# Optimization experiments

Hardware: AMD Instinct MI355X
Metric: run time of the kernel (lower is better)

## Reference

```python
"""Hybrid bidirectional encoder trunk (2 layers) applied to two request groups with shared weights.

Per layer (sandwich RMSNorm around every sub-layer, post-norm output added to the residual):
  1. half-step SwiGLU FFN (macaron, residual weight 1/2)
  2. parallel token mixers on one normalised input, from ONE combined input projection:
     A) Conformer convolution module (GLU -> centred depthwise conv w=31 -> LayerNorm -> swish -> pointwise)
     B) bidirectional multi-scale retention (chunkwise recurrent, forward + backward scans with separate decays)
     branches merged by per-channel sigmoid gates computed from the input, then one output projection
  3. cross-attention (4 heads) into 256 memory tokens
  4. half-step SwiGLU FFN (macaron, residual weight 1/2)

Inputs:  x_prompt (BATCH, SEQ, D_MODEL), x_sample (DEC_BATCH, DEC_SEQ, D_MODEL),
         mem_prompt (BATCH, 256, D_MODEL), mem_sample (DEC_BATCH, 256, D_MODEL), weights stacked over DEPTH.
Outputs: (y_prompt (BATCH, SEQ, D_MODEL), y_sample (DEC_BATCH, DEC_SEQ, D_MODEL)).
"""
import jax, jax.numpy as jnp
from jax import lax

D_MODEL = 1024
BATCH = 8
SEQ = 4096
DEPTH = 2
DEC_BATCH = 1
DEC_SEQ = 16384

N_MEM = 256
D_FF = 2816
CONV_DIM = 512
CONV_WIDTH = 31
RET_HEADS = 8
RET_HEAD_DIM = 64
RET_DIM = RET_HEADS * RET_HEAD_DIM
RET_CHUNK = 128
XATTN_HEADS = 4
XATTN_HEAD_DIM = D_MODEL // XATTN_HEADS
ROPE_BASE = 10000.0
NORM_EPS = 1e-6
N_NORMS = 8
IN_COLS = 2 * CONV_DIM + 4 * RET_DIM + 2 * D_MODEL


def rmsnorm(x, g):
    xf = x.astype(jnp.float32)
    y = xf * lax.rsqrt(jnp.mean(xf * xf, axis=-1, keepdims=True) + NORM_EPS)
    return (y * g.astype(jnp.float32)).astype(x.dtype)


def swiglu_ffn(h, w_gu, w_down):
    gate, up = jnp.split(h @ w_gu, 2, axis=-1)
    return (jax.nn.silu(gate) * up) @ w_down


def rotary(x):
    s, dh = x.shape[1], x.shape[-1]
    half = dh // 2
    inv_freq = ROPE_BASE ** (-jnp.arange(half, dtype=jnp.float32) / half)
    ang = jnp.arange(s, dtype=jnp.float32)[:, None] * inv_freq[None, :]
    cos = jnp.cos(ang)[None, :, None, :]
    sin = jnp.sin(ang)[None, :, None, :]
    xf = x.astype(jnp.float32)
    x1, x2 = xf[..., :half], xf[..., half:]
    return jnp.concatenate([x1 * cos - x2 * sin, x1 * sin + x2 * cos], axis=-1)


def retention_direction(q, k, v, decay_param, include_diag):
    b, s, h, dh = q.shape
    c = RET_CHUNK
    n = s // c
    qc = q.reshape(b, n, c, h, dh)
    kc = k.reshape(b, n, c, h, dh)
    vc = v.reshape(b, n, c, h, dh)
    log_gamma = -jnp.exp(decay_param.astype(jnp.float32))
    pos = jnp.arange(c, dtype=jnp.float32)
    rel = pos[:, None] - pos[None, :]
    mask = (rel >= 0) if include_diag else (rel > 0)
    intra_decay = jnp.where(mask[None], jnp.exp(log_gamma[:, None, None] * jnp.where(mask, rel, 0.0)[None]), 0.0)
    scores = jnp.einsum('bnihd,bnjhd->bnhij', qc, kc) * intra_decay[None, None]
    intra = jnp.einsum('bnhij,bnjhd->bnihd', scores, vc)
    k_dec = jnp.exp(log_gamma[None, :] * (c - 1.0 - pos)[:, None])
    chunk_kv = jnp.einsum('bnjhd,bnjhe->nbhde', kc * k_dec[None, None, :, :, None], vc)
    chunk_decay = jnp.exp(log_gamma * c)[None, :, None, None]

    def step(state, kv):
        return state * chunk_decay + kv, state

    _, prev = lax.scan(step, jnp.zeros((b, h, dh, dh), jnp.float32), chunk_kv)
    q_dec = jnp.exp(log_gamma[None, :] * (pos + 1.0)[:, None])
    cross = jnp.einsum('bnihd,nbhde->bnihe', qc * q_dec[None, None, :, :, None], prev)
    return (intra + cross).reshape(b, s, h, dh)


def retention_branch(q, k, v, g, decay_fwd, decay_bwd, gn_g, w_out):
    b, s, _ = q.shape
    shp = (b, s, RET_HEADS, RET_HEAD_DIM)
    qr = rotary(q.reshape(shp))
    kr = rotary(k.reshape(shp)) * (RET_HEAD_DIM ** -0.5)
    vf = v.reshape(shp).astype(jnp.float32)
    fwd = retention_direction(qr, kr, vf, decay_fwd, True)
    bwd = jnp.flip(retention_direction(jnp.flip(qr, 1), jnp.flip(kr, 1), jnp.flip(vf, 1), decay_bwd, False), 1)
    y = fwd + bwd
    mu = jnp.mean(y, axis=-1, keepdims=True)
    var = jnp.mean(jnp.square(y - mu), axis=-1, keepdims=True)
    y = (y - mu) * lax.rsqrt(var + NORM_EPS) * gn_g.astype(jnp.float32).reshape(RET_HEADS, RET_HEAD_DIM)
    y = y.reshape(b, s, RET_DIM).astype(q.dtype)
    return (jax.nn.silu(g) * y) @ w_out


def conformer_conv_branch(a, dw_w, dw_b, ln_g, ln_b, w_pw):
    val, gate = jnp.split(a, 2, axis=-1)
    u = val * jax.nn.sigmoid(gate)
    pad = CONV_WIDTH // 2
    u = lax.conv_general_dilated(u, dw_w[:, None, :].astype(u.dtype), window_strides=(1,), padding=[(pad, pad)],
                                 dimension_numbers=('NWC', 'WIO', 'NWC'), feature_group_count=CONV_DIM) + dw_b
    uf = u.astype(jnp.float32)
    mu = jnp.mean(uf, axis=-1, keepdims=True)
    var = jnp.mean(jnp.square(uf - mu), axis=-1, keepdims=True)
    uf = (uf - mu) * lax.rsqrt(var + NORM_EPS) * ln_g.astype(jnp.float32) + ln_b.astype(jnp.float32)
    return jax.nn.silu(uf).astype(a.dtype) @ w_pw


def memory_cross_attention(h, mem, mem_g, w_q, w_kv, w_o):
    b, s, _ = h.shape
    m = mem.shape[1]
    q = (h @ w_q).reshape(b, s, XATTN_HEADS, XATTN_HEAD_DIM)
    kv = (rmsnorm(mem, mem_g) @ w_kv).reshape(b, m, 2, XATTN_HEADS, XATTN_HEAD_DIM)
    k, v = kv[:, :, 0], kv[:, :, 1]
    logits = jnp.einsum('bshd,bmhd->bhsm', q.astype(jnp.float32), k.astype(jnp.float32)) * (XATTN_HEAD_DIM ** -0.5)
    p = jax.nn.softmax(logits, axis=-1).astype(v.dtype)
    o = jnp.einsum('bhsm,bmhd->bshd', p, v).reshape(b, s, D_MODEL)
    return o @ w_o


def trunk(x, mem, norm_g, ffn1_w_gu, ffn1_w_down, w_in, conv_dw_w, conv_dw_b, conv_ln_g, conv_ln_b, conv_w_pw,
          ret_decay_fwd, ret_decay_bwd, ret_gn_g, ret_w_out, gate_b, w_mix_out, mem_norm_g,
          xattn_w_q, xattn_w_kv, xattn_w_o, ffn2_w_gu, ffn2_w_down):
    splits = [2 * CONV_DIM, 2 * CONV_DIM + RET_DIM, 2 * CONV_DIM + 2 * RET_DIM,
              2 * CONV_DIM + 3 * RET_DIM, 2 * CONV_DIM + 4 * RET_DIM]
    for l in range(DEPTH):
        f = swiglu_ffn(rmsnorm(x, norm_g[l, 0]), ffn1_w_gu[l], ffn1_w_down[l])
        x = x + 0.5 * rmsnorm(f, norm_g[l, 1])
        h = rmsnorm(x, norm_g[l, 2])
        proj = h @ w_in[l]
        conv_in, q, k, v, g, gate_logits = jnp.split(proj, splits, axis=-1)
        conv_out = conformer_conv_branch(conv_in, conv_dw_w[l], conv_dw_b[l], conv_ln_g[l], conv_ln_b[l], conv_w_pw[l])
        ret_out = retention_branch(q, k, v, g, ret_decay_fwd[l], ret_decay_bwd[l], ret_gn_g[l], ret_w_out[l])
        gate_conv, gate_ret = jnp.split(jax.nn.sigmoid(gate_logits + gate_b[l]), 2, axis=-1)
        mixed = (gate_conv * conv_out + gate_ret * ret_out) @ w_mix_out[l]
        x = x + rmsnorm(mixed, norm_g[l, 3])
        a = memory_cross_attention(rmsnorm(x, norm_g[l, 4]), mem, mem_norm_g[l], xattn_w_q[l], xattn_w_kv[l], xattn_w_o[l])
        x = x + rmsnorm(a, norm_g[l, 5])
        f = swiglu_ffn(rmsnorm(x, norm_g[l, 6]), ffn2_w_gu[l], ffn2_w_down[l])
        x = x + 0.5 * rmsnorm(f, norm_g[l, 7])
    return x


def setup_inputs(seed: int = 0) -> dict:
    key = jax.random.key(seed)
    ks = jax.random.split(key, 32)

    def w(k, shape, fan_in):
        return jax.random.normal(k, shape, jnp.float32) * (fan_in ** -0.5)

    def gain(k, shape):
        return 1.0 + 0.05 * jax.random.normal(k, shape, jnp.float32)

    def small(k, shape):
        return 0.02 * jax.random.normal(k, shape, jnp.float32)

    decay_base = jnp.log(-jnp.log1p(-(2.0 ** (-5.0 - jnp.arange(RET_HEADS, dtype=jnp.float32)))))
    return {
        'x_prompt': jax.random.normal(ks[0], (BATCH, SEQ, D_MODEL), jnp.float32),
        'x_sample': jax.random.normal(ks[1], (DEC_BATCH, DEC_SEQ, D_MODEL), jnp.float32),
        'mem_prompt': jax.random.normal(ks[2], (BATCH, N_MEM, D_MODEL), jnp.float32),
        'mem_sample': jax.random.normal(ks[3], (DEC_BATCH, N_MEM, D_MODEL), jnp.float32),
        'norm_g': gain(ks[4], (DEPTH, N_NORMS, D_MODEL)),
        'ffn1_w_gu': w(ks[5], (DEPTH, D_MODEL, 2 * D_FF), D_MODEL),
        'ffn1_w_down': w(ks[6], (DEPTH, D_FF, D_MODEL), D_FF),
        'w_in': w(ks[7], (DEPTH, D_MODEL, IN_COLS), D_MODEL),
        'conv_dw_w': w(ks[8], (DEPTH, CONV_WIDTH, CONV_DIM), CONV_WIDTH),
        'conv_dw_b': small(ks[9], (DEPTH, CONV_DIM)),
        'conv_ln_g': gain(ks[10], (DEPTH, CONV_DIM)),
        'conv_ln_b': small(ks[11], (DEPTH, CONV_DIM)),
        'conv_w_pw': w(ks[12], (DEPTH, CONV_DIM, D_MODEL), CONV_DIM),
        'ret_decay_fwd': decay_base[None, :] + 0.1 * jax.random.normal(ks[13], (DEPTH, RET_HEADS), jnp.float32),
        'ret_decay_bwd': decay_base[None, :] + 0.1 * jax.random.normal(ks[14], (DEPTH, RET_HEADS), jnp.float32),
        'ret_gn_g': gain(ks[15], (DEPTH, RET_DIM)),
        'ret_w_out': w(ks[16], (DEPTH, RET_DIM, D_MODEL), RET_DIM),
        'gate_b': small(ks[17], (DEPTH, 2 * D_MODEL)),
        'w_mix_out': w(ks[18], (DEPTH, D_MODEL, D_MODEL), D_MODEL),
        'mem_norm_g': gain(ks[19], (DEPTH, D_MODEL)),
        'xattn_w_q': w(ks[20], (DEPTH, D_MODEL, D_MODEL), D_MODEL),
        'xattn_w_kv': w(ks[21], (DEPTH, D_MODEL, 2 * D_MODEL), D_MODEL),
        'xattn_w_o': w(ks[22], (DEPTH, D_MODEL, D_MODEL), D_MODEL),
        'ffn2_w_gu': w(ks[23], (DEPTH, D_MODEL, 2 * D_FF), D_MODEL),
        'ffn2_w_down': w(ks[24], (DEPTH, D_FF, D_MODEL), D_FF),
    }


def reference(x_prompt, x_sample, mem_prompt, mem_sample, norm_g, ffn1_w_gu, ffn1_w_down, w_in,
              conv_dw_w, conv_dw_b, conv_ln_g, conv_ln_b, conv_w_pw, ret_decay_fwd, ret_decay_bwd,
              ret_gn_g, ret_w_out, gate_b, w_mix_out, mem_norm_g, xattn_w_q, xattn_w_kv, xattn_w_o,
              ffn2_w_gu, ffn2_w_down):
    y_prompt = trunk(x_prompt, mem_prompt, norm_g, ffn1_w_gu, ffn1_w_down, w_in, conv_dw_w, conv_dw_b,
                     conv_ln_g, conv_ln_b, conv_w_pw, ret_decay_fwd, ret_decay_bwd, ret_gn_g, ret_w_out,
                     gate_b, w_mix_out, mem_norm_g, xattn_w_q, xattn_w_kv, xattn_w_o, ffn2_w_gu, ffn2_w_down)
    y_sample = trunk(x_sample, mem_sample, norm_g, ffn1_w_gu, ffn1_w_down, w_in, conv_dw_w, conv_dw_b,
                     conv_ln_g, conv_ln_b, conv_w_pw, ret_decay_fwd, ret_decay_bwd, ret_gn_g, ret_w_out,
                     gate_b, w_mix_out, mem_norm_g, xattn_w_q, xattn_w_kv, xattn_w_o, ffn2_w_gu, ffn2_w_down)
    return (y_prompt, y_sample)
```

## Files before the change

### kernel.hip

```cpp
#include <hip/hip_runtime.h>
#include <hip/hip_bf16.h>
#include <hip/hip_cooperative_groups.h>
#include <cstdio>
#include <cmath>
namespace cg = cooperative_groups;

#ifndef PROBE
#define PROBE 0
#endif
#ifndef SINGLE_LAUNCH
#define SINGLE_LAUNCH 1
#endif

#define DEV __device__ __forceinline__
typedef unsigned short bf16_t;
typedef short bf16x8 __attribute__((ext_vector_type(8)));
typedef short bf16x4 __attribute__((ext_vector_type(4)));
typedef float f32x4 __attribute__((ext_vector_type(4)));
typedef unsigned u32x4 __attribute__((ext_vector_type(4)));
typedef unsigned u32x2 __attribute__((ext_vector_type(2)));

constexpr int TG = 16384;
constexpr int NGRP = 3;
constexpr int PC = 5120;
// ... 326 lines not shown
        const float fr = (float)rev;
        rot[idx] = make_float2(__builtin_amdgcn_cosf(fr), __builtin_amdgcn_sinf(fr));
    }
    bf16_t* memn = (bf16_t*)(p.ws + WS_MEMN);
    const int lane = tid0 & 63, gw = bid0 * 8 + (tid0 >> 6), nw = gridDim.x * 8;
    for (int rr = gw; rr < 2 * 2304; rr += nw) {
        const int l = rr / 2304, row = rr - l * 2304;
        const float* src = row < 2048 ? p.in[2] + (size_t)row * 1024 : p.in[3] + (size_t)(row - 2048) * 1024;
        const float* mg = p.in[19] + l * 1024;
        f32x4 x[4]; float ss = 0.f;
#pragma unroll
        for (int i = 0; i < 4; ++i) { x[i] = *(const f32x4*)(src + i * 256 + lane * 4); ss += x[i][0] * x[i][0] + x[i][1] * x[i][1] + x[i][2] * x[i][2] + x[i][3] * x[i][3]; }
        ss = wave_sum(ss);
        const float r = 1.0f / sqrtf(ss * (1.f / 1024.f) + 1e-6f);
#pragma unroll
        for (int i = 0; i < 4; ++i) {
            const f32x4 gg = *(const f32x4*)(mg + i * 256 + lane * 4);
            u32x2 w; w[0] = cvt_pk_bf16(x[i][0] * r * gg[0], x[i][1] * r * gg[1]); w[1] = cvt_pk_bf16(x[i][2] * r * gg[2], x[i][3] * r * gg[3]);
            *(u32x2*)(memn + (size_t)rr * 1024 + i * 256 + lane * 4) = w;
        }
    }
}

DEV void rowwise_phase(const float* __restrict__ Xsrc, float* __restrict__ X, const float* __restrict__ F, const float scale,
                       const float* __restrict__ gpost, const float* __restrict__ gnext, bf16_t* __restrict__ H) {
    const int tid0 = TIDX, bid0 = BIDX;
    const int lane = tid0 & 63, gw = bid0 * 8 + (tid0 >> 6), nw = gridDim.x * 8;
    for (int row = gw; row < TG; row += nw) {
        f32x4 x[4];
#pragma unroll
        for (int i = 0; i < 4; ++i) x[i] = *(const f32x4*)(Xsrc + (size_t)row * 1024 + i * 256 + lane * 4);
        if (F) {
            f32x4 f[4]; float ss = 0.f;
#pragma unroll
            for (int i = 0; i < 4; ++i) { f[i] = *(const f32x4*)(F + (size_t)row * 1024 + i * 256 + lane * 4); ss += f[i][0] * f[i][0] + f[i][1] * f[i][1] + f[i][2] * f[i][2] + f[i][3] * f[i][3]; }
            ss = wave_sum(ss);
            const float r = scale / sqrtf(ss * (1.f / 1024.f) + 1e-6f);
#pragma unroll
            for (int i = 0; i < 4; ++i) { const f32x4 gp = *(const f32x4*)(gpost + i * 256 + lane * 4); x[i] += f[i] * r * gp; }
        }
#pragma unroll
        for (int i = 0; i < 4; ++i) *(f32x4*)(X + (size_t)row * 1024 + i * 256 + lane * 4) = x[i];
        if (gnext) {
            float ss = 0.f;
#pragma unroll
            for (int i = 0; i < 4; ++i) ss += x[i][0] * x[i][0] + x[i][1] * x[i][1] + x[i][2] * x[i][2] + x[i][3] * x[i][3];
            ss = wave_sum(ss);
            const float r = 1.0f / sqrtf(ss * (1.f / 1024.f) + 1e-6f);
#pragma unroll
            for (int i = 0; i < 4; ++i) {
                const f32x4 gg = *(const f32x4*)(gnext + i * 256 + lane * 4);
                u32x2 w; w[0] = cvt_pk_bf16(x[i][0] * r * gg[0], x[i][1] * r * gg[1]); w[1] = cvt_pk_bf16(x[i][2] * r * gg[2], x[i][3] * r * gg[3]);
                *(u32x2*)(H + (size_t)row * 1024 + i * 256 + lane * 4) = w;
            }
        }
    }
}

DEV void conv_phase(const bf16_t* __restrict__ PROJ, bf16_t* __restrict__ CV, const float* __restrict__ dw_w, const float* __restrict__ dw_b,
                    const float* __restrict__ ln_g, const float* __restrict__ ln_b, const int S) {
    bf16_t* us = (bf16_t*)g_lds;
    float* red = (float*)(g_lds + 62 * 512 * 2);
    float* stat = red + 8 * 32 * 2;
    const int tid = TIDX, bid = BIDX, c = tid, wid = tid >> 6, lane = tid & 63;
    float w[31];
#pragma unroll
    for (int k = 0; k < 31; ++k) w[k] = dw_w[k * 512 + c];
    const float bias = dw_b[c], lg = ln_g[c], lb = ln_b[c];
    for (int u = bid; u < TG / 32; u += gridDim.x) {
        const int t0 = u * 32, seq = t0 / S, pos0 = t0 - seq * S;
        __syncthreads();
        const int cg8 = (tid & 63) * 8;
#pragma unroll
        for (int it = 0; it < 8; ++it) {
            const int tt = it * 8 + (tid >> 6);
            if (tt < 62) {
                const int pos = pos0 - 15 + tt;
                u32x4 o = {0u, 0u, 0u, 0u};
                if (pos >= 0 && pos < S) {
                    const bf16_t* pr = PROJ + (size_t)(seq * S + pos) * PC;
                    const u32x4 v = *(const u32x4*)(pr + cg8), gt = *(const u32x4*)(pr + 512 + cg8);
#pragma unroll
                    for (int q = 0; q < 4; ++q) o[q] = cvt_pk_bf16(bflo(v[q]) * sigmoidf_(bflo(gt[q])), bfhi(v[q]) * sigmoidf_(bfhi(gt[q])));
                }
                *(u32x4*)(us + tt * 512 + cg8) = o;
            }
        }
        __syncthreads();
        float acc[32];
#pragma unroll
        for (int seg = 0; seg < 4; ++seg) {
#pragma unroll
            for (int s = 0; s < 8; ++s) acc[seg * 8 + s] = bias;
#pragma unroll
            for (int kk = 0; kk < 38; ++kk) {
                const float uv = bf2f(us[(seg * 8 + kk) * 512 + c]);
#pragma unroll
                for (int s = 0; s < 8; ++s) { const int k = kk - s; if (k >= 0 && k < 31) acc[seg * 8 + s] += w[k] * uv; }
            }
        }
#pragma unroll
        for (int s = 0; s < 32; ++s) {
            const float s1 = wave_sum(acc[s]), s2 = wave_sum(acc[s] * acc[s]);
            if (lane == 0) { red[(wid * 32 + s) * 2] = s1; red[(wid * 32 + s) * 2 + 1] = s2; }
        }
        __syncthreads();
        if (tid < 32) {
            float s1 = 0.f, s2 = 0.f;
#pragma unroll
            for (int q = 0; q < 8; ++q) { s1 += red[(q * 32 + tid) * 2]; s2 += red[(q * 32 + tid) * 2 + 1]; }
            const float mean = s1 * (1.f / 512.f), var = fmaxf(s2 * (1.f / 512.f) - mean * mean, 0.f);
            stat[tid * 2] = mean; stat[tid * 2 + 1] = 1.0f / sqrtf(var + 1e-6f);
        }
        __syncthreads();
#pragma unroll
        for (int s = 0; s < 32; ++s) {
            const float y = (acc[s] - stat[s * 2]) * stat[s * 2 + 1] * lg + lb;
            CV[(size_t)(t0 + s) * 512 + c] = f2bf(siluf_(y));
        }
    }
}

template <int I> DEV float bfel(const u32x4& v) { return (I & 1) ? bfhi(v[I >> 1]) : bflo(v[I >> 1]); }

DEV void r1_phase(const bf16_t* __restrict__ PROJ, const float2* __restrict__ rot, float* __restrict__ KVST,
                  const float* __restrict__ dec_f, const float* __restrict__ dec_b, const int S) {
    bf16_t* vT = (bf16_t*)g_lds; bf16_t* kTf = vT + 64 * 136; bf16_t* kTb = kTf + 64 * 136;
    const int tid = TIDX, bid = BIDX, wid = tid >> 6, lane = tid & 63, fr = lane & 15, fq = lane >> 4;
    const int j = tid >> 2, dq = (tid & 3) * 8;
    for (int unit = bid; unit < (TG / 128) * 8; unit += gridDim.x) {
        const int cidx = unit >> 3, h = unit & 7, t0 = cidx * 128, seq = t0 / S, pos0 = t0 - seq * S;
        const float lgf2 = -expf(dec_f[h]) * 1.4426950408889634f, lgb2 = -expf(dec_b[h]) * 1.4426950408889634f;
        __syncthreads();
        const bf16_t* pr = PROJ + (size_t)(t0 + j) * PC;
        const u32x4 k1 = *(const u32x4*)(pr + C_K + h * 64 + dq), k2 = *(const u32x4*)(pr + C_K + h * 64 + 32 + dq);
        const float2* rp = rot + (size_t)(pos0 + j) * 32 + dq;
        const float df = exp2f(lgf2 * (float)(127 - j)), db = exp2f(lgb2 * (float)j);
#pragma unroll
        for (int i = 0; i < 8; ++i) {
            const float a = (i & 1) ? bfhi(k1[i >> 1]) : bflo(k1[i >> 1]), b = (i & 1) ? bfhi(k2[i >> 1]) : bflo(k2[i >> 1]);
            const float2 cs = rp[i];
            const float r1 = (a * cs.x - b * cs.y) * 0.125f, r2 = (a * cs.y + b * cs.x) * 0.125f;
            kTf[(dq + i) * 136 + j] = f2bf(r1 * df); kTf[(32 + dq + i) * 136 + j] = f2bf(r2 * df);
            kTb[(dq + i) * 136 + j] = f2bf(r1 * db); kTb[(32 + dq + i) * 136 + j] = f2bf(r2 * db);
        }
        {
            const int e0 = (tid & 3) * 16;
            const u32x4 v1 = *(const u32x4*)(pr + C_V + h * 64 + e0), v2 = *(const u32x4*)(pr + C_V + h * 64 + e0 + 8);
#pragma unroll
            for (int i = 0; i < 4; ++i) {
                vT[(e0 + 2 * i) * 136 + j] = (bf16_t)(v1[i] & 0xffffu); vT[(e0 + 2 * i + 1) * 136 + j] = (bf16_t)(v1[i] >> 16);
                vT[(e0 + 8 + 2 * i) * 136 + j] = (bf16_t)(v2[i] & 0xffffu); vT[(e0 + 8 + 2 * i + 1) * 136 + j] = (bf16_t)(v2[i] >> 16);
            }
        }
        __syncthreads();
        const int dir = wid >> 2, et = wid & 3;
        const bf16_t* kT = dir ? kTb : kTf;
        bf16x8 a[4];
#pragma unroll
        for (int ks = 0; ks < 4; ++ks) a[ks] = *(const bf16x8*)(vT + (et * 16 + fr) * 136 + ks * 32 + fq * 8);
        float* o = KVST + ((size_t)(cidx * 8 + h) * 2 + dir) * 4096;
#pragma unroll
        for (int dt = 0; dt < 4; ++dt) {
            f32x4 acc = {0.f, 0.f, 0.f, 0.f};
#pragma unroll
            for (int ks = 0; ks < 4; ++ks) {
                const bf16x8 b = *(const bf16x8*)(kT + (dt * 16 + fr) * 136 + ks * 32 + fq * 8);
                acc = __builtin_amdgcn_mfma_f32_16x16x32_bf16(a[ks], b, acc, 0, 0, 0);
            }
#pragma unroll
            for (int jj = 0; jj < 4; ++jj) o[(et * 16 + fq * 4 + jj) * 64 + dt * 16 + fr] = acc[jj];
        }
    }
}

DEV void r2_phase(const float* __restrict__ KVST, bf16_t* __restrict__ PREV, const float* __restrict__ dec_f, const float* __restrict__ dec_b, const int S) {
    const int NC = S / 128, nseq = TG / S, total = nseq * 8 * 2 * 4096;
    const int tid0 = TIDX, bid0 = BIDX;
    for (int idx = bid0 * NTHREADS + tid0; idx < total; idx += gridDim.x * NTHREADS) {
        const int elem = idx & 4095, dir = (idx >> 12) & 1, h = (idx >> 13) & 7, seq = idx >> 16;
        const float lg = -expf((dir ? dec_b : dec_f)[h]);
        const float cd = expf(lg * 128.f);
        float st = 0.f;
#pragma unroll 8
        for (int n = 0; n < NC; ++n) {
            const int nn = dir ? NC - 1 - n : n;
            const size_t o = ((size_t)((seq * NC + nn) * 8 + h) * 2 + dir) * 4096 + elem;
            PREV[o] = f2bf(st);
            st = st * cd + KVST[o];
        }
    }
}

DEV void r3_phase(const bf16_t* __restrict__ PROJ, const float2* __restrict__ rot, const bf16_t* __restrict__ PREV, bf16_t* __restrict__ RT,
                  const float* __restrict__ dec_f, const float* __restrict__ dec_b, const float* __restrict__ gn_g, const int S) {
    bf16_t* Qs = (bf16_t*)g_lds; bf16_t* Ks = Qs + 128 * 72; bf16_t* vT = Ks + 128 * 72;
    const int tid = TIDX, bid = BIDX, wid = tid >> 6, lane = tid & 63, fr = lane & 15, fq = lane >> 4;
    const int j = tid >> 2, dq = (tid & 3) * 8;
    for (int unit = bid; unit < (TG / 128) * 8; unit += gridDim.x) {
        const int cidx = unit >> 3, h = unit & 7, t0 = cidx * 128, seq = t0 / S, pos0 = t0 - seq * S;
        const float lgf2 = -expf(dec_f[h]) * 1.4426950408889634f, lgb2 = -expf(dec_b[h]) * 1.4426950408889634f;
        __syncthreads();
        {
            const bf16_t* pr = PROJ + (size_t)(t0 + j) * PC;
            const u32x4 q1 = *(const u32x4*)(pr + C_Q + h * 64 + dq), q2 = *(const u32x4*)(pr + C_Q + h * 64 + 32 + dq);
            const u32x4 k1 = *(const u32x4*)(pr + C_K + h * 64 + dq), k2 = *(const u32x4*)(pr + C_K + h * 64 + 32 + dq);
            const float2* rp = rot + (size_t)(pos0 + j) * 32 + dq;
            u32x4 oq1, oq2, ok1, ok2;
#pragma unroll
            for (int i = 0; i < 4; ++i) {
                const float2 c0 = rp[2 * i], c1 = rp[2 * i + 1];
                const float qa0 = bflo(q1[i]), qa1 = bfhi(q1[i]), qb0 = bflo(q2[i]), qb1 = bfhi(q2[i]);
                const float ka0 = bflo(k1[i]), ka1 = bfhi(k1[i]), kb0 = bflo(k2[i]), kb1 = bfhi(k2[i]);
                oq1[i] = cvt_pk_bf16(qa0 * c0.x - qb0 * c0.y, qa1 * c1.x - qb1 * c1.y);
                oq2[i] = cvt_pk_bf16(qa0 * c0.y + qb0 * c0.x, qa1 * c1.y + qb1 * c1.x);
                ok1[i] = cvt_pk_bf16((ka0 * c0.x - kb0 * c0.y) * 0.125f, (ka1 * c1.x - kb1 * c1.y) * 0.125f);
                ok2[i] = cvt_pk_bf16((ka0 * c0.y + kb0 * c0.x) * 0.125f, (ka1 * c1.y + kb1 * c1.x) * 0.125f);
            }
            *(u32x4*)(Qs + j * 72 + dq) = oq1; *(u32x4*)(Qs + j * 72 + 32 + dq) = oq2;
            *(u32x4*)(Ks + j * 72 + dq) = ok1; *(u32x4*)(Ks + j * 72 + 32 + dq) = ok2;
            const int e0 = (tid & 3) * 16;
            const u32x4 v1 = *(const u32x4*)(pr + C_V + h * 64 + e0), v2 = *(const u32x4*)(pr + C_V + h * 64 + e0 + 8);
#pragma unroll
            for (int i = 0; i < 4; ++i) {
                vT[(e0 + 2 * i) * 136 + j] = (bf16_t)(v1[i] & 0xffffu); vT[(e0 + 2 * i + 1) * 136 + j] = (bf16_t)(v1[i] >> 16);
                vT[(e0 + 8 + 2 * i) * 136 + j] = (bf16_t)(v2[i] & 0xffffu); vT[(e0 + 8 + 2 * i + 1) * 136 + j] = (bf16_t)(v2[i] >> 16);
            }
        }
        __syncthreads();
        const int i0 = wid * 16, ii = i0 + fr;
        bf16x8 bq[2];
#pragma unroll
        for (int ks = 0; ks < 2; ++ks) bq[ks] = *(const bf16x8*)(Qs + (i0 + fr) * 72 + ks * 32 + fq * 8);
        f32x4 s[8];
#pragma unroll
        for (int jt = 0; jt < 8; ++jt) {
            s[jt] = (f32x4){0.f, 0.f, 0.f, 0.f};
#pragma unroll
            for (int ks = 0; ks < 2; ++ks) {
                const bf16x8 a = *(const bf16x8*)(Ks + (jt * 16 + fr) * 72 + ks * 32 + fq * 8);
                s[jt] = __builtin_amdgcn_mfma_f32_16x16x32_bf16(a, bq[ks], s[jt], 0, 0, 0);
            }
#pragma unroll
            for (int jj = 0; jj < 4; ++jj) {
                const int delta = ii - (jt * 16 + fq * 4 + jj);
                const float fac = delta >= 0 ? exp2f(lgf2 * (float)delta) : exp2f(lgb2 * (float)(-delta));
                s[jt][jj] *= fac;
            }
        }
        bf16x8 bp[4];
#pragma unroll
        for (int k2 = 0; k2 < 4; ++k2) {
            u32x4 w; w[0] = cvt_pk_bf16(s[2 * k2][0], s[2 * k2][1]); w[1] = cvt_pk_bf16(s[2 * k2][2], s[2 * k2][3]);
            w[2] = cvt_pk_bf16(s[2 * k2 + 1][0], s[2 * k2 + 1][1]); w[3] = cvt_pk_bf16(s[2 * k2 + 1][2], s[2 * k2 + 1][3]);
            bp[k2] = __builtin_bit_cast(bf16x8, w);
        }
        const bf16_t* pf = PREV + ((size_t)(cidx * 8 + h) * 2) * 4096;
        const bf16_t* pb = pf + 4096;
        const float qf = exp2f(lgf2 * (float)(ii + 1)), qb = exp2f(lgb2 * (float)(128 - ii));
        f32x4 o[4];
#pragma unroll
        for (int et = 0; et < 4; ++et) {
            o[et] = (f32x4){0.f, 0.f, 0.f, 0.f};
#pragma unroll
            for (int k2 = 0; k2 < 4; ++k2) {
                const u32x2 lo = *(const u32x2*)(vT + (et * 16 + fr) * 136 + (2 * k2) * 16 + fq * 4);
                const u32x2 hi = *(const u32x2*)(vT + (et * 16 + fr) * 136 + (2 * k2 + 1) * 16 + fq * 4);
                u32x4 w; w[0] = lo[0]; w[1] = lo[1]; w[2] = hi[0]; w[3] = hi[1];
                o[et] = __builtin_amdgcn_mfma_f32_16x16x32_bf16(__builtin_bit_cast(bf16x8, w), bp[k2], o[et], 0, 0, 0);
            }
            f32x4 cf = {0.f, 0.f, 0.f, 0.f}, cb = {0.f, 0.f, 0.f, 0.f};
#pragma unroll
            for (int ks = 0; ks < 2; ++ks) {
                const bf16x8 af = *(const bf16x8*)(pf + (et * 16 + fr) * 64 + ks * 32 + fq * 8);
                const bf16x8 ab = *(const bf16x8*)(pb + (et * 16 + fr) * 64 + ks * 32 + fq * 8);
                cf = __builtin_amdgcn_mfma_f32_16x16x32_bf16(af, bq[ks], cf, 0, 0, 0);
                cb = __builtin_amdgcn_mfma_f32_16x16x32_bf16(ab, bq[ks], cb, 0, 0, 0);
            }
            o[et] += cf * qf + cb * qb;
        }
        float sum = 0.f;
#pragma unroll
        for (int et = 0; et < 4; ++et) sum += (o[et][0] + o[et][1]) + (o[et][2] + o[et][3]);
        sum += __shfl_xor(sum, 16); sum += __shfl_xor(sum, 32);
        const float mu = sum * (1.f / 64.f);
        float vs = 0.f;
#pragma unroll
        for (int et = 0; et < 4; ++et) { const f32x4 d = o[et] - mu; vs += (d[0] * d[0] + d[1] * d[1]) + (d[2] * d[2] + d[3] * d[3]); }
        vs += __shfl_xor(vs, 16); vs += __shfl_xor(vs, 32);
        const float rstd = 1.0f / sqrtf(vs * (1.f / 64.f) + 1e-6f);
        const size_t tok = (size_t)(t0 + ii);
#pragma unroll
        for (int et = 0; et < 4; ++et) {
            const int e = et * 16 + fq * 4;
            const u32x2 gg = *(const u32x2*)(PROJ + tok * PC + C_G + h * 64 + e);
            const f32x4 gn = *(const f32x4*)(gn_g + h * 64 + e);
            const f32x4 y = (o[et] - mu) * rstd * gn;
            u32x2 w; w[0] = cvt_pk_bf16(siluf_(bflo(gg[0])) * y[0], siluf_(bfhi(gg[0])) * y[1]); w[1] = cvt_pk_bf16(siluf_(bflo(gg[1])) * y[2], siluf_(bfhi(gg[1])) * y[3]);
            *(u32x2*)(RT + tok * 512 + h * 64 + e) = w;
        }
    }
}

DEV void attn_phase(const bf16_t* __restrict__ Q, const bf16_t* __restrict__ Kmem, const bf16_t* __restrict__ VmemT, bf16_t* __restrict__ O, const int S, const int g) {
    const int tid = TIDX, bid = BIDX, wid = tid >> 6, lane = tid & 63, fr = lane & 15, fq = lane >> 4;
    for (int unit = bid; unit < (TG / 128) * 4; unit += gridDim.x) {
        const int qb = unit >> 2, h = unit & 3, t0 = qb * 128, seq = t0 / S, b = (g < 2) ? g * 4 + seq : 8;
        const size_t tok = (size_t)(t0 + wid * 16 + fr);
        bf16x8 bq[8];
#pragma unroll
        for (int ks = 0; ks < 8; ++ks) bq[ks] = *(const bf16x8*)(Q + tok * 1024 + h * 256 + ks * 32 + fq * 8);
        const bf16_t* kb = Kmem + (size_t)(b * 256) * 1024 + h * 256;
        f32x4 s[16];
#pragma unroll
        for (int mt = 0; mt < 16; ++mt) {
            s[mt] = (f32x4){0.f, 0.f, 0.f, 0.f};
#pragma unroll
            for (int ks = 0; ks < 8; ++ks) {
                const bf16x8 a = *(const bf16x8*)(kb + (size_t)(mt * 16 + fr) * 1024 + ks * 32 + fq * 8);
                s[mt] = __builtin_amdgcn_mfma_f32_16x16x32_bf16(a, bq[ks], s[mt], 0, 0, 0);
            }
        }
        float mx = -3.0e38f;
#pragma unroll
        for (int mt = 0; mt < 16; ++mt) mx = fmaxf(mx, fmaxf(fmaxf(s[mt][0], s[mt][1]), fmaxf(s[mt][2], s[mt][3])));
        mx = fmaxf(mx, __shfl_xor(mx, 16)); mx = fmaxf(mx, __shfl_xor(mx, 32));
        float l = 0.f;
#pragma unroll
        for (int mt = 0; mt < 16; ++mt) {
#pragma unroll
            for (int jj = 0; jj < 4; ++jj) { const float pv = __expf(s[mt][jj] - mx); s[mt][jj] = pv; l += pv; }
        }
        l += __shfl_xor(l, 16); l += __shfl_xor(l, 32);
        const float il = 1.0f / l;
        bf16x8 bp[8];
#pragma unroll
        for (int k2 = 0; k2 < 8; ++k2) {
            u32x4 w; w[0] = cvt_pk_bf16(s[2 * k2][0], s[2 * k2][1]); w[1] = cvt_pk_bf16(s[2 * k2][2], s[2 * k2][3]);
            w[2] = cvt_pk_bf16(s[2 * k2 + 1][0], s[2 * k2 + 1][1]); w[3] = cvt_pk_bf16(s[2 * k2 + 1][2], s[2 * k2 + 1][3]);
            bp[k2] = __builtin_bit_cast(bf16x8, w);
        }
        const bf16_t* vb = VmemT + ((size_t)(b * 4 + h) * 256) * 256;
#pragma unroll
        for (int dt = 0; dt < 16; ++dt) {
            f32x4 o = {0.f, 0.f, 0.f, 0.f};
#pragma unroll
            for (int k2 = 0; k2 < 8; ++k2) {
                const u32x2 lo = *(const u32x2*)(vb + (size_t)(dt * 16 + fr) * 256 + (2 * k2) * 16 + fq * 4);
                const u32x2 hi = *(const u32x2*)(vb + (size_t)(dt * 16 + fr) * 256 + (2 * k2 + 1) * 16 + fq * 4);
                u32x4 w; w[0] = lo[0]; w[1] = lo[1]; w[2] = hi[0]; w[3] = hi[1];
                o = __builtin_amdgcn_mfma_f32_16x16x32_bf16(__builtin_bit_cast(bf16x8, w), bp[k2], o, 0, 0, 0);
            }
            u32x2 w; w[0] = cvt_pk_bf16(o[0] * il, o[1] * il); w[1] = cvt_pk_bf16(o[2] * il, o[3] * il);
            *(u32x2*)(O + tok * 1024 + h * 256 + dt * 16 + fq * 4) = w;
        }
    }
}

#define XB_TMO      128
#define XB_XCNT(j)  (256  + 64 * (j))
#define XB_XSUB(j)  (1280 + 64 * (j))
#define XB_XGEN(j)  (2304 + 64 * (j))
#define XB_TOP      3328
#define XB_TOPGEN   3392
#define XCD_BAR_WORDS 3456
#define XB_SPIN_CAP (1u << 22)
DEV unsigned xb_ld(unsigned* p)              { return __hip_atomic_load(p, __ATOMIC_RELAXED, __HIP_MEMORY_SCOPE_AGENT); }
DEV unsigned xb_add(unsigned* p, unsigned v) { return __hip_atomic_fetch_add(p, v, __ATOMIC_RELAXED, __HIP_MEMORY_SCOPE_AGENT); }
DEV unsigned xb_xcc_id() { return (unsigned)__builtin_amdgcn_s_getreg((3 << 11) | 20) & 0xFu; }
#define XB_SPIN(cond, bar) do { unsigned _sp = 0; while (cond) { __builtin_amdgcn_s_sleep(1); \
    if ((++_sp & 255u) == 0u) { if (xb_ld(&(bar)[XB_TMO])) break; if (_sp > XB_SPIN_CAP) { atomicAdd(&(bar)[XB_TMO], 1u); break; } } } } while (0)
struct XcdBarrier { unsigned* bar; unsigned x; volatile LAS unsigned* st; };
DEV XcdBarrier xcd_barrier_post(unsigned* bar, volatile LAS unsigned* st) {
    XcdBarrier b; b.bar = bar; b.x = xb_xcc_id(); b.st = st;
    if (threadIdx.x == 0) (void)xb_add(&bar[XB_XCNT(b.x)], 1u);
    return b;
}
DEV void xcd_barrier_complete(unsigned* bar, unsigned x, unsigned& nloc, unsigned& nx) {
    const unsigned G = gridDim.x * gridDim.y * gridDim.z;
    unsigned sum, cnt, mine, sp = 0u;
    for (;;) {
        sum = 0u; cnt = 0u; mine = 0u;
#pragma unroll
        for (unsigned j = 0; j < 16; ++j) { const unsigned c = xb_ld(&bar[XB_XCNT(j)]); sum += c; cnt += (c > 0u) ? 1u : 0u; mine = (j == x) ? c : mine; }
        if (sum == G) break;
        __builtin_amdgcn_s_sleep(1);
        if ((++sp & 255u) == 0u) { if (xb_ld(&bar[XB_TMO])) break; if (sp > XB_SPIN_CAP) { atomicAdd(&bar[XB_TMO], 1u); break; } }
    }
    nloc = mine > 0u ? mine : 1u; nx = cnt > 0u ? cnt : 1u;
}
DEV void xcd_barrier(const XcdBarrier& b) {
    asm volatile("s_waitcnt vmcnt(0)" ::: "memory");
    __syncthreads();
    if (threadIdx.x == 0) {
        unsigned* bar = b.bar;
        __builtin_amdgcn_s_waitcnt(0);
        unsigned nloc = b.st[0], nx = b.st[1];
        if (nloc == 0u) { xcd_barrier_complete(bar, b.x, nloc, nx); b.st[0] = nloc; b.st[1] = nx; }
        const unsigned old = xb_add(&bar[XB_XSUB(b.x)], 1u);
        const unsigned gen = old / nloc;
        if (old + 1u == (gen + 1u) * nloc) {
            __builtin_amdgcn_fence(__ATOMIC_RELEASE, "agent");
            asm volatile("s_waitcnt vmcnt(0)" ::: "memory");
            const unsigned og = xb_add(&bar[XB_TOP], 1u);
            const unsigned tg = og / nx;
            if (og + 1u == (tg + 1u) * nx) xb_add(&bar[XB_TOPGEN], 1u);
            else XB_SPIN(xb_ld(&bar[XB_TOPGEN]) == tg, bar);
            __builtin_amdgcn_fence(__ATOMIC_ACQUIRE, "agent");
            xb_add(&bar[XB_XGEN(b.x)], 1u);
            asm volatile("s_waitcnt vmcnt(0)" ::: "memory");
        } else {
            XB_SPIN(xb_ld(&bar[XB_XGEN(b.x)]) == gen, bar);
            __builtin_amdgcn_fence(__ATOMIC_ACQUIRE, "agent");
            asm volatile("s_waitcnt vmcnt(0)" ::: "memory");
        }
    }
    __syncthreads();
}

constexpr int PH_PER_GROUP = 35, N_PHASES = 2 + NGRP * PH_PER_GROUP;

DEV void run_phase(const Params& p, const int ph) {
    unsigned char* ws = p.ws;
#ifndef DIS_SETUP
    if (ph == 0) { setup_phase(p); return; }
#endif
    bf16_t* H = (bf16_t*)(ws + WS_H); bf16_t* HID = (bf16_t*)(ws + WS_HID); bf16_t* PROJ = (bf16_t*)(ws + WS_PROJ);
    float* F = (float*)(ws + WS_F); bf16_t* MIXB = (bf16_t*)(ws + WS_MIXB); bf16_t* QB = (bf16_t*)(ws + WS_QB); bf16_t* OB = (bf16_t*)(ws + WS_OB);
    bf16_t* CV = (bf16_t*)(ws + WS_CV); bf16_t* RT = (bf16_t*)(ws + WS_RT);
    float* KVST = (float*)(ws + WS_KVST); bf16_t* PREV = (bf16_t*)(ws + WS_PREV);
    const float2* rot = (const float2*)(ws + WS_ROT);
    GemmDesc gd{};
    int kind = 0;
    int g = 0, l = 0, s = 0;
    if (ph == 1) {
        gd.A = (const bf16_t*)(ws + WS_MEMN); gd.Bt = (const bf16_t*)(ws + WS_WT) + O_KV; gd.M = 2 * 2304; gd.N = 2048; gd.K = 1024; gd.epi = EPI_KV;
        gd.out = ws + WS_KMEM; gd.out2 = (bf16_t*)(ws + WS_VMEMT); gd.bt_layer_stride = WL;
    } else {
        const int idx = ph - 2; g = idx / PH_PER_GROUP; const int r = idx - g * PH_PER_GROUP;
        if (r < 18) { l = 0; s = r; } else { l = 1; s = r - 17; }
    }
    const int S = (g < 2) ? 4096 : 16384;
    const bf16_t* W = (const bf16_t*)(ws + WS_WT) + (size_t)l * WL;
    const float* ng = p.in[4] + (size_t)l * 8 * 1024;
    const float* xin = (g < 2) ? p.in[0] + (size_t)g * TG * 1024 : p.in[1];
    float* X = p.out + (size_t)g * TG * 1024;
    const float* rw_src = X; const float* rw_F = nullptr; float rw_scale = 1.f; const float* rw_gpost = nullptr; const float* rw_gnext = nullptr;
    if (ph >= 2) {
        switch (s) {
        case 0: kind = 1; rw_src = xin; rw_gnext = ng + 0 * 1024; break;
        case 1: gd.A = H; gd.Bt = W + O_GU1; gd.M = TG; gd.N = 5632; gd.K = 1024; gd.epi = EPI_SWIGLU; gd.out = HID; break;
        case 2: gd.A = HID; gd.Bt = W + O_D1; gd.M = TG; gd.N = 1024; gd.K = 2816; gd.epi = EPI_F32; gd.out = F; break;
        case 3: kind = 1; rw_F = F; rw_scale = 0.5f; rw_gpost = ng + 1 * 1024; rw_gnext = ng + 2 * 1024; break;
        case 4: gd.A = H; gd.Bt = W + O_IN; gd.M = TG; gd.N = PC; gd.K = 1024; gd.epi = EPI_PROJ; gd.out = PROJ; gd.gate_b = p.in[17] + (size_t)l * 2048; break;
        case 5: kind = 2; break;
        case 6: kind = 3; break;
        case 7: kind = 4; break;
        case 8: gd.A = CV; gd.Bt = W + O_PW; gd.M = TG; gd.N = 1024; gd.K = 512; gd.epi = EPI_MIX; gd.out = MIXB; gd.A2 = RT; gd.Bt2 = W + O_RO; gd.K2 = 512; gd.proj = PROJ; break;
        case 9: gd.A = MIXB; gd.Bt = W + O_MIX; gd.M = TG; gd.N = 1024; gd.K = 1024; gd.epi = EPI_F32; gd.out = F; break;
        case 10: kind = 1; rw_F = F; rw_scale = 1.f; rw_gpost = ng + 3 * 1024; rw_gnext = ng + 4 * 1024; break;
        case 11: gd.A = H; gd.Bt = W + O_Q; gd.M = TG; gd.N = 1024; gd.K = 1024; gd.epi = EPI_BF16; gd.out = QB; break;
        case 12: kind = 5; break;
        case 13: gd.A = OB; gd.Bt = W + O_O; gd.M = TG; gd.N = 1024; gd.K = 1024; gd.epi = EPI_F32; gd.out = F; break;
        case 14: kind = 1; rw_F = F; rw_scale = 1.f; rw_gpost = ng + 5 * 1024; rw_gnext = ng + 6 * 1024; break;
        case 15: gd.A = H; gd.Bt = W + O_GU2; gd.M = TG; gd.N = 5632; gd.K = 1024; gd.epi = EPI_SWIGLU; gd.out = HID; break;
        case 16: gd.A = HID; gd.Bt = W + O_D2; gd.M = TG; gd.N = 1024; gd.K = 2816; gd.epi = EPI_F32; gd.out = F; break;
        default: kind = 1; rw_F = F; rw_scale = 0.5f; rw_gpost = ng + 7 * 1024; rw_gnext = (l == 0) ? p.in[4] + (size_t)8 * 1024 : nullptr; break;
        }
    }
    if (kind == 0) {
#ifndef DIS_GEMM
        switch (gd.epi) {
        case EPI_F32: gemm_phase<EPI_F32>(gd); break;
        case EPI_BF16: gemm_phase<EPI_BF16>(gd); break;
        case EPI_SWIGLU: gemm_phase<EPI_SWIGLU>(gd); break;
        case EPI_PROJ: gemm_phase<EPI_PROJ>(gd); break;
        case EPI_MIX: gemm_phase<EPI_MIX>(gd); break;
        default: gemm_phase<EPI_KV>(gd); break;
        }
#endif
    }
    else if (kind == 1) {
#if PROBE == 5
        rowwise_phase(rw_src, (float*)HID, rw_F, rw_scale, rw_gpost, rw_gnext, H);
#endif
        rowwise_phase(rw_src, X, rw_F, rw_scale, rw_gpost, rw_gnext, H);
    }
#ifndef DIS_REST
    else if (kind == 2) {
#if PROBE == 3
        for (int rep = 0; rep < 2; ++rep)
#endif
        conv_phase(PROJ, CV, p.in[8] + (size_t)l * 31 * 512, p.in[9] + l * 512, p.in[10] + l * 512, p.in[11] + l * 512, S);
#if PROBE == 4
        for (int rep = 0; rep < 2; ++rep)
#endif
        r1_phase(PROJ, rot, KVST, p.in[13] + l * 8, p.in[14] + l * 8, S);
    } else if (kind == 3) r2_phase(KVST, PREV, p.in[13] + l * 8, p.in[14] + l * 8, S);
    else if (kind == 4)
#if PROBE == 4
        for (int rep = 0; rep < 2; ++rep)
#endif
        r3_phase(PROJ, rot, PREV, RT, p.in[13] + l * 8, p.in[14] + l * 8, p.in[15] + l * 512, S);
    else {
#if PROBE == 2
        for (int rep = 0; rep < 2; ++rep)
#endif
        attn_phase(QB, (const bf16_t*)(ws + WS_KMEM) + (size_t)l * 2304 * 1024, (const bf16_t*)(ws + WS_VMEMT) + (size_t)l * 2304 * 1024, OB, S, g);
    }
#endif
}

__global__ void __launch_bounds__(NTHREADS) mega(const Params p) {
#if SINGLE_LAUNCH
    volatile LAS unsigned* st = (volatile LAS unsigned*)((LAS unsigned char*)g_lds + 131072);
    if (threadIdx.x == 0) { st[0] = 0u; st[1] = 0u; }
    __syncthreads();
    const XcdBarrier xb = xcd_barrier_post((unsigned*)(p.ws + WS_BAR), st);
#endif
    for (int ph = p.ph_begin; ph < p.ph_end; ++ph) {
        run_phase(p, ph);
#if SINGLE_LAUNCH
        if (ph + 1 < p.ph_end) {
            if (ph == 0) cg::this_grid().sync();
            else {
                xcd_barrier(xb);
#if PROBE == 1
                xcd_barrier(xb); xcd_barrier(xb);
#endif
            }
        }
#endif
    }
}

extern "C" void kernel_launch(void* const* d_in, const int* in_sizes, int n_in, void* d_out, int out_size, void* d_ws, size_t ws_size, hipStream_t stream) {
    static int grid = 0;
    if (grid == 0) {
        if (n_in != 25 || ws_size < WS_END) { fprintf(stderr, "kernel_launch: need 25 inputs and >= %zu bytes of workspace (got %d, %zu)\n", (size_t)WS_END, n_in, ws_size); grid = -1; return; }
        int dev = 0, cus = 0, per_cu = 0;
        hipGetDevice(&dev);
        hipDeviceGetAttribute(&cus, hipDeviceAttributeMultiprocessorCount, dev);
        if (hipFuncSetAttribute((const void*)mega, hipFuncAttributeMaxDynamicSharedMemorySize, LDS_BYTES) != hipSuccess) { fprintf(stderr, "kernel_launch: hipFuncSetAttribute failed\n"); grid = -1; return; }
        hipOccupancyMaxActiveBlocksPerMultiprocessor(&per_cu, (const void*)mega, NTHREADS, LDS_BYTES);
        if (per_cu < 1) per_cu = 1;
        (void)hipGetLastError();
        grid = cus * 1;
    }
    if (grid < 0) return;
    Params p{};
    for (int i = 0; i < 25; ++i) p.in[i] = (const float*)d_in[i];
    p.out = (float*)d_out; p.ws = (unsigned char*)d_ws;
    for (int i = 0; i < 32; ++i) p.inv_freq[i] = (float)pow(10000.0, -(double)i / 32.0);
#if SINGLE_LAUNCH
    p.ph_begin = 0; p.ph_end = N_PHASES;
    hipMemsetAsync((unsigned char*)d_ws + WS_BAR, 0, 16384, stream);
    void* args[] = {&p};
    hipError_t e = hipLaunchCooperativeKernel((const void*)mega, dim3(grid), dim3(NTHREADS), args, LDS_BYTES, stream);
    if (e != hipSuccess) fprintf(stderr, "cooperative launch failed: %s (grid %d)\n", hipGetErrorString(e), grid);
#else
    for (int ph = 0; ph < N_PHASES; ++ph) {
        p.ph_begin = ph; p.ph_end = ph + 1;
        hipLaunchKernelGGL(mega, dim3(grid), dim3(NTHREADS), LDS_BYTES, stream, p);
    }
#endif
}
```

Before: 9.167 ms.

## Stage cross-attention K/V through swizzled LDS and process two query tiles per unit

The cross-attention phase now copies memory K and V^T tiles into LDS with an XOR swizzle, in 128-column halves, instead of each wave reading them straight from global memory. Each work unit covers 256 query tokens, two 128-token subtiles, so every LDS fragment feeds two MFMAs. The aim is to cut redundant global and L2 traffic for K/V and raise MFMA density per load. In exchange it adds block-wide syncs, holds twice the score registers (s[2][16]), and halves the number of units, which may lower occupancy and load balance across the grid.

After: 8.258 ms. 1.11x faster.

```diff
diff --git a/kernel.hip b/kernel.hip
--- a/kernel.hip
+++ b/kernel.hip
@@ -652,57 +652,92 @@
     }
 }
 
+DEV int att_sw(int key) { return (key & 3) | ((key >> 1) & 12); }
 DEV void attn_phase(const bf16_t* __restrict__ Q, const bf16_t* __restrict__ Kmem, const bf16_t* __restrict__ VmemT, bf16_t* __restrict__ O, const int S, const int g) {
+    LAS unsigned char* lds = (LAS unsigned char*)g_lds;
     const int tid = TIDX, bid = BIDX, wid = tid >> 6, lane = tid & 63, fr = lane & 15, fq = lane >> 4;
-    for (int unit = bid; unit < (TG / 128) * 4; unit += gridDim.x) {
-        const int qb = unit >> 2, h = unit & 3, t0 = qb * 128, seq = t0 / S, b = (g < 2) ? g * 4 + seq : 8;
-        const size_t tok = (size_t)(t0 + wid * 16 + fr);
-        bf16x8 bq[8];
-#pragma unroll
-        for (int ks = 0; ks < 8; ++ks) bq[ks] = *(const bf16x8*)(Q + tok * 1024 + h * 256 + ks * 32 + fq * 8);
+    for (int unit = bid; unit < (TG / 256) * 4; unit += gridDim.x) {
+        const int qb = unit >> 2, h = unit & 3, t0 = qb * 256, seq = t0 / S, b = (g < 2) ? g * 4 + seq : 8;
         const bf16_t* kb = Kmem + (size_t)(b * 256) * 1024 + h * 256;
-        f32x4 s[16];
-#pragma unroll
-        for (int mt = 0; mt < 16; ++mt) {
-            s[mt] = (f32x4){0.f, 0.f, 0.f, 0.f};
-#pragma unroll
-            for (int ks = 0; ks < 8; ++ks) {
-                const bf16x8 a = *(const bf16x8*)(kb + (size_t)(mt * 16 + fr) * 1024 + ks * 32 + fq * 8);
-                s[mt] = __builtin_amdgcn_mfma_f32_16x16x32_bf16(a, bq[ks], s[mt], 0, 0, 0);
-            }
-        }
-        float mx = -3.0e38f;
-#pragma unroll
-        for (int mt = 0; mt < 16; ++mt) mx = fmaxf(mx, fmaxf(fmaxf(s[mt][0], s[mt][1]), fmaxf(s[mt][2], s[mt][3])));
-        mx = fmaxf(mx, __shfl_xor(mx, 16)); mx = fmaxf(mx, __shfl_xor(mx, 32));
-        float l = 0.f;
-#pragma unroll
-        for (int mt = 0; mt < 16; ++mt) {
-#pragma unroll
-            for (int jj = 0; jj < 4; ++jj) { const float pv = __expf(s[mt][jj] - mx); s[mt][jj] = pv; l += pv; }
-        }
-        l += __shfl_xor(l, 16); l += __shfl_xor(l, 32);
-        const float il = 1.0f / l;
-        bf16x8 bp[8];
-#pragma unroll
-        for (int k2 = 0; k2 < 8; ++k2) {
-            u32x4 w; w[0] = cvt_pk_bf16(s[2 * k2][0], s[2 * k2][1]); w[1] = cvt_pk_bf16(s[2 * k2][2], s[2 * k2][3]);
-            w[2] = cvt_pk_bf16(s[2 * k2 + 1][0], s[2 * k2 + 1][1]); w[3] = cvt_pk_bf16(s[2 * k2 + 1][2], s[2 * k2 + 1][3]);
-            bp[k2] = __builtin_bit_cast(bf16x8, w);
-        }
         const bf16_t* vb = VmemT + ((size_t)(b * 4 + h) * 256) * 256;
-#pragma unroll
-        for (int dt = 0; dt < 16; ++dt) {
-            f32x4 o = {0.f, 0.f, 0.f, 0.f};
+        const size_t tok0 = (size_t)(t0 + wid * 16 + fr), tok1 = tok0 + 128;
+        f32x4 s[2][16];
+#pragma unroll
+        for (int mt = 0; mt < 16; ++mt) { s[0][mt] = (f32x4){0.f, 0.f, 0.f, 0.f}; s[1][mt] = (f32x4){0.f, 0.f, 0.f, 0.f}; }
+#pragma unroll 1
+        for (int half = 0; half < 2; ++half) {
+            __syncthreads();
+#pragma unroll
+            for (int i = 0; i < 8; ++i) {
+                const int idx = tid + 512 * i, key = idx >> 4, ch = idx & 15;
+                const u32x4 v = *(const u32x4*)(kb + (size_t)key * 1024 + half * 128 + ch * 8);
+                *(LAS u32x4*)(lds + key * 256 + ((ch ^ att_sw(key)) << 4)) = v;
+            }
+            bf16x8 bq[2][4];
+#pragma unroll
+            for (int ks = 0; ks < 4; ++ks) {
+                bq[0][ks] = *(const bf16x8*)(Q + tok0 * 1024 + h * 256 + half * 128 + ks * 32 + fq * 8);
+                bq[1][ks] = *(const bf16x8*)(Q + tok1 * 1024 + h * 256 + half * 128 + ks * 32 + fq * 8);
+            }
+            __syncthreads();
+#pragma unroll
+            for (int mt = 0; mt < 16; ++mt) {
+                const int key = 32 * (mt >> 1) + (fr >> 2) * 8 + (mt & 1) * 4 + (fr & 3);
+#pragma unroll
+                for (int ks = 0; ks < 4; ++ks) {
+                    const bf16x8 a = *(const LAS bf16x8*)(lds + key * 256 + (((ks * 4 + fq) ^ fr) << 4));
+                    s[0][mt] = __builtin_amdgcn_mfma_f32_16x16x32_bf16(a, bq[0][ks], s[0][mt], 0, 0, 0);
+                    s[1][mt] = __builtin_amdgcn_mfma_f32_16x16x32_bf16(a, bq[1][ks], s[1][mt], 0, 0, 0);
+                }
+            }
+        }
+        bf16x8 bp[2][8]; float il[2];
+#pragma unroll
+        for (int qs = 0; qs < 2; ++qs) {
+            float mx = -3.0e38f;
+#pragma unroll
+            for (int mt = 0; mt < 16; ++mt) mx = fmaxf(mx, fmaxf(fmaxf(s[qs][mt][0], s[qs][mt][1]), fmaxf(s[qs][mt][2], s[qs][mt][3])));
+            mx = fmaxf(mx, __shfl_xor(mx, 16)); mx = fmaxf(mx, __shfl_xor(mx, 32));
+            float l = 0.f;
+#pragma unroll
+            for (int mt = 0; mt < 16; ++mt) {
+#pragma unroll
+                for (int jj = 0; jj < 4; ++jj) { const float pv = __expf(s[qs][mt][jj] - mx); s[qs][mt][jj] = pv; l += pv; }
+            }
+            l += __shfl_xor(l, 16); l += __shfl_xor(l, 32);
+            il[qs] = 1.0f / l;
 #pragma unroll
             for (int k2 = 0; k2 < 8; ++k2) {
-                const u32x2 lo = *(const u32x2*)(vb + (size_t)(dt * 16 + fr) * 256 + (2 * k2) * 16 + fq * 4);
-                const u32x2 hi = *(const u32x2*)(vb + (size_t)(dt * 16 + fr) * 256 + (2 * k2 + 1) * 16 + fq * 4);
-                u32x4 w; w[0] = lo[0]; w[1] = lo[1]; w[2] = hi[0]; w[3] = hi[1];
-                o = __builtin_amdgcn_mfma_f32_16x16x32_bf16(__builtin_bit_cast(bf16x8, w), bp[k2], o, 0, 0, 0);
-            }
-            u32x2 w; w[0] = cvt_pk_bf16(o[0] * il, o[1] * il); w[1] = cvt_pk_bf16(o[2] * il, o[3] * il);
-            *(u32x2*)(O + tok * 1024 + h * 256 + dt * 16 + fq * 4) = w;
+                u32x4 w; w[0] = cvt_pk_bf16(s[qs][2 * k2][0], s[qs][2 * k2][1]); w[1] = cvt_pk_bf16(s[qs][2 * k2][2], s[qs][2 * k2][3]);
+                w[2] = cvt_pk_bf16(s[qs][2 * k2 + 1][0], s[qs][2 * k2 + 1][1]); w[3] = cvt_pk_bf16(s[qs][2 * k2 + 1][2], s[qs][2 * k2 + 1][3]);
+                bp[qs][k2] = __builtin_bit_cast(bf16x8, w);
+            }
+        }
+#pragma unroll 1
+        for (int half = 0; half < 2; ++half) {
+            __syncthreads();
+#pragma unroll
+            for (int i = 0; i < 8; ++i) {
+                const int idx = tid + 512 * i, dd = idx >> 5, ch = idx & 31;
+                const u32x4 v = *(const u32x4*)(vb + (size_t)(half * 128 + dd) * 256 + ch * 8);
+                *(LAS u32x4*)(lds + dd * 512 + ((ch ^ (dd & 15)) << 4)) = v;
+            }
+            __syncthreads();
+#pragma unroll
+            for (int dt = 0; dt < 8; ++dt) {
+                f32x4 o0 = {0.f, 0.f, 0.f, 0.f}, o1 = {0.f, 0.f, 0.f, 0.f};
+#pragma unroll
+                for (int k2 = 0; k2 < 8; ++k2) {
+                    const bf16x8 a = *(const LAS bf16x8*)(lds + (dt * 16 + fr) * 512 + (((k2 * 4 + fq) ^ fr) << 4));
+                    o0 = __builtin_amdgcn_mfma_f32_16x16x32_bf16(a, bp[0][k2], o0, 0, 0, 0);
+                    o1 = __builtin_amdgcn_mfma_f32_16x16x32_bf16(a, bp[1][k2], o1, 0, 0, 0);
+                }
+                const int dcol = h * 256 + half * 128 + dt * 16 + fq * 4;
+                u32x2 w; w[0] = cvt_pk_bf16(o0[0] * il[0], o0[1] * il[0]); w[1] = cvt_pk_bf16(o0[2] * il[0], o0[3] * il[0]);
+                *(u32x2*)(O + tok0 * 1024 + dcol) = w;
+                w[0] = cvt_pk_bf16(o1[0] * il[1], o1[1] * il[1]); w[1] = cvt_pk_bf16(o1[2] * il[1], o1[3] * il[1]);
+                *(u32x2*)(O + tok1 * 1024 + dcol) = w;
+            }
         }
     }
 }
```
